# Kernel optimization log

Hardware: AMD Instinct MI355X
Metric: run time of the kernel (lower is better)

Reference implementation:

```python
import jax, jax.numpy as jnp
from jax import lax
import numpy as np

D_MODEL = 1024
BATCH = 16
SEQ = 256
DEPTH = 4
DEC_BATCH = 4
DEC_SEQ = 4096
PAST_LEN = 256

GRID_W = 64
HEAD_DIM = 64
GLA_HEADS = 4
GLA_DK = 64
GLA_DV = 64
GLA_GATE_RANK = 16
GLA_TAU = 16.0
GLA_CHUNK = 64
SWA_Q_HEADS = 4
SWA_KV_HEADS = 2
SWA_REP = SWA_Q_HEADS // SWA_KV_HEADS
SWA_WINDOW = 128
SWA_BLOCK = 128
FNET_GROUPS = 4
FNET_GROUP_CH = 64
MLA_HEADS = 4
MLA_Q_RANK = 256
MLA_KV_RANK = 128
MLA_NOPE = 64
MLA_ROPE = 32
MLA_V = 64
D_FF = 2816
FFN_RES = 0.5
N_MOD = 9
ROPE_BASE = 10000.0
EPS = 1e-6
Q_BLOCK = 128
NEG_INF = -1e30

IN_SIZES = (
    GLA_HEADS * GLA_DK, GLA_HEADS * GLA_DK, GLA_HEADS * GLA_DV, GLA_HEADS * GLA_DV,
    GLA_GATE_RANK, GLA_GATE_RANK,
    SWA_Q_HEADS * HEAD_DIM, SWA_KV_HEADS * HEAD_DIM, SWA_KV_HEADS * HEAD_DIM,
    FNET_GROUPS * FNET_GROUP_CH,
    MLA_Q_RANK, MLA_KV_RANK, MLA_ROPE,
)
D_IN = sum(IN_SIZES)
MIX_WIDTH = GLA_HEADS * GLA_DV + SWA_Q_HEADS * HEAD_DIM + FNET_GROUPS * FNET_GROUP_CH + MLA_HEADS * MLA_V


def _rmsnorm(x, g):
    xf = x.astype(jnp.float32)
    y = xf * lax.rsqrt(jnp.mean(xf * xf, axis=-1, keepdims=True) + EPS)
    return (y * g.astype(jnp.float32)).astype(x.dtype)


def _split_cols(z):
    offs = np.cumsum(IN_SIZES)[:-1].tolist()
    return jnp.split(z, offs, axis=-1)


def _split_heads(z, n_heads):
    b, s, _ = z.shape
    return z.reshape(b, s, n_heads, -1).transpose(0, 2, 1, 3)


def _merge_heads(z):
    b, h, s, d = z.shape
    return z.transpose(0, 2, 1, 3).reshape(b, s, h * d)


def _rope_1d(x, pos):
    dim = x.shape[-1]
    inv = ROPE_BASE ** (-jnp.arange(0, dim, 2, dtype=jnp.float32) / dim)
    ang = pos[:, None] * inv[None, :]
    cos, sin = jnp.cos(ang), jnp.sin(ang)
    x1, x2 = jnp.split(x.astype(jnp.float32), 2, axis=-1)
    return jnp.concatenate([x1 * cos - x2 * sin, x2 * cos + x1 * sin], axis=-1).astype(x.dtype)


def _rope_axial(x):
    t = jnp.arange(x.shape[-2])
    rows = (t // GRID_W).astype(jnp.float32)
    cols = (t % GRID_W).astype(jnp.float32)
    half = x.shape[-1] // 2
    return jnp.concatenate([_rope_1d(x[..., :half], rows), _rope_1d(x[..., half:], cols)], axis=-1)


def _softmax_with_sink(s, sink):
    if sink is None:
        return jax.nn.softmax(s, axis=-1)
    sk = sink.astype(jnp.float32).reshape(sink.shape + (1,) * (s.ndim - 3))[None]
    m = jnp.maximum(jnp.max(s, axis=-1, keepdims=True), sk)
    e = jnp.exp(s - m)
    return e / (jnp.sum(e, axis=-1, keepdims=True) + jnp.exp(sk - m))


def _dense_attention(q, k, v, sink=None):
    b, g, r, sq, d = q.shape
    nq = sq // Q_BLOCK
    scale = d ** -0.5
    qb = jnp.moveaxis(q.reshape(b, g, r, nq, Q_BLOCK, d), 3, 0)

    def one_block(qblk):
        s = jnp.einsum("bgrqd,bgkd->bgrqk", qblk, k).astype(jnp.float32) * scale
        p = _softmax_with_sink(s, sink)
        return jnp.einsum("bgrqk,bgkd->bgrqd", p.astype(v.dtype), v)

    o = lax.map(one_block, qb)
    return jnp.moveaxis(o, 0, 3).reshape(b, g, r, sq, v.shape[-1])


def _window_attention(q, k, v, k_ctx, v_ctx, sink):
    b, g, r, s, d = q.shape
    nb = s // SWA_BLOCK
    kw_len = 3 * SWA_BLOCK

    def bands(t):
        tb = jnp.pad(t, ((0, 0), (0, 0), (SWA_BLOCK, SWA_BLOCK), (0, 0))).reshape(b, g, nb + 2, SWA_BLOCK, t.shape[-1])
        return jnp.concatenate([tb[:, :, :-2], tb[:, :, 1:-1], tb[:, :, 2:]], axis=3)

    kw, vw = bands(k), bands(v)
    qb = q.reshape(b, g, r, nb, SWA_BLOCK, d)
    scale = d ** -0.5
    s_loc = jnp.einsum("bgrnqd,bgnkd->bgrnqk", qb, kw).astype(jnp.float32) * scale
    s_ctx = jnp.einsum("bgrnqd,bgcd->bgrnqc", qb, k_ctx).astype(jnp.float32) * scale
    qpos = jnp.arange(nb)[:, None, None] * SWA_BLOCK + jnp.arange(SWA_BLOCK)[None, :, None]
    kpos = jnp.arange(nb)[:, None, None] * SWA_BLOCK - SWA_BLOCK + jnp.arange(kw_len)[None, None, :]
    valid = (jnp.abs(qpos - kpos) <= SWA_WINDOW) & (kpos >= 0) & (kpos < s)
    s_loc = jnp.where(valid, s_loc, NEG_INF)
    p = _softmax_with_sink(jnp.concatenate([s_loc, s_ctx], axis=-1), sink).astype(v.dtype)
    o = (jnp.einsum("bgrnqk,bgnkd->bgrnqd", p[..., :kw_len], vw)
         + jnp.einsum("bgrnqc,bgcd->bgrnqd", p[..., kw_len:], v_ctx))
    return o.reshape(b, g, r, s, d)


def _gla_scan(q, k, v, log_a, s0):
    b, h, s, _ = q.shape
    dv = v.shape[-1]
    n = s // GLA_CHUNK

    def chunks(t):
        return jnp.moveaxis(t.astype(jnp.float32).reshape(b, h, n, GLA_CHUNK, t.shape[-1]), 2, 0)

    causal = jnp.tril(jnp.ones((GLA_CHUNK, GLA_CHUNK), dtype=bool))

    def step(state, inp):
        qc, kc, vc, ac = inp
        cum = jnp.cumsum(ac, axis=-2)
        last = cum[..., -1:, :]
        q_dec = qc * jnp.exp(cum)
        k_inv = kc * jnp.exp(-cum)
        att = jnp.where(causal, jnp.einsum("bhid,bhjd->bhij", q_dec, k_inv), 0.0)
        o = jnp.einsum("bhij,bhjv->bhiv", att, vc) + jnp.einsum("bhid,bhdv->bhiv", q_dec, state)
        state = (jnp.exp(last)[..., 0, :, None] * state
                 + jnp.einsum("bhjd,bhjv->bhdv", kc * jnp.exp(last - cum), vc))
        return state, o

    state, o = lax.scan(step, s0.astype(jnp.float32), (chunks(q), chunks(k), chunks(v), chunks(log_a)))
    return jnp.moveaxis(o, 0, 2).reshape(b, h, s, dv), state


def _gla_mixer(q, k, v, r, a_f, a_b, lp, s0_f, s0_b):
    qh = _split_heads(q, GLA_HEADS) * (GLA_DK ** -0.5)
    kh = _split_heads(k, GLA_HEADS)
    vh = _split_heads(v, GLA_HEADS)

    def log_decay(a, i):
        logit = (a @ lp["gla_w_gate"][i] + lp["gla_b_gate"][i]).astype(jnp.float32)
        return _split_heads(jax.nn.log_sigmoid(logit) / GLA_TAU, GLA_HEADS)

    def flip(t):
        return jnp.flip(t, axis=2)

    o_f, st_f = _gla_scan(qh, kh, vh, log_decay(a_f, 0), s0_f)
    o_b, st_b = _gla_scan(flip(qh), flip(kh), flip(vh), flip(log_decay(a_b, 1)), s0_b)
    o = _rmsnorm(o_f + flip(o_b), lp["gla_g_out"]).astype(r.dtype)
    return _merge_heads(o) * jax.nn.silu(r), st_f, st_b


def _fourier_mix(z):
    b, s, _ = z.shape
    zg = z.astype(jnp.float32).reshape(b, s, FNET_GROUPS, FNET_GROUP_CH)
    y = jnp.fft.fft2(zg, axes=(1, 3), norm="ortho").real
    return y.reshape(b, s, FNET_GROUPS * FNET_GROUP_CH).astype(z.dtype)


def _mla_expand(c_kv, w_kv_b):
    b, s, _ = c_kv.shape
    kv = (c_kv @ w_kv_b).reshape(b, s, MLA_HEADS, MLA_NOPE + MLA_V).transpose(0, 2, 1, 3)
    return kv[..., :MLA_NOPE], kv[..., MLA_NOPE:]


def _token_mix(h, lp, ctx):
    b, s, _ = h.shape
    latent = ctx is not None
    (q_g, k_g, v_g, r_g, a_f, a_b, q_s, k_s, v_s, z_f, q_a, kv_a, k_r) = _split_cols(h @ lp["w_in"])

    if latent:
        s0_f, s0_b = ctx["gla"][:, 0], ctx["gla"][:, 1]
    else:
        s0_f = jnp.zeros((b, GLA_HEADS, GLA_DK, GLA_DV), jnp.float32)
        s0_b = s0_f
    o_gla, st_f, st_b = _gla_mixer(q_g, k_g, v_g, r_g, a_f, a_b, lp, s0_f, s0_b)

    qs = _split_heads(q_s, SWA_Q_HEADS)
    ks = _split_heads(k_s, SWA_KV_HEADS)
    vs = _split_heads(v_s, SWA_KV_HEADS)
    sink = lp["swa_sink"].reshape(SWA_KV_HEADS, SWA_REP)
    if latent:
        qs = _rope_axial(qs).reshape(b, SWA_KV_HEADS, SWA_REP, s, HEAD_DIM)
        o_swa = _window_attention(qs, _rope_axial(ks), vs, ctx["swa_k"], ctx["swa_v"], sink)
    else:
        o_swa = _dense_attention(qs.reshape(b, SWA_KV_HEADS, SWA_REP, s, HEAD_DIM), ks, vs, sink)
    o_swa = _merge_heads(o_swa.reshape(b, SWA_Q_HEADS, s, HEAD_DIM))

    o_fft = _fourier_mix(z_f)

    c_kv = _rmsnorm(kv_a, lp["mla_g_kv"])
    q_m = (_rmsnorm(q_a, lp["mla_g_q"]) @ lp["mla_w_q_b"]).reshape(b, s, MLA_HEADS, MLA_NOPE + MLA_ROPE).transpose(0, 2, 1, 3)
    k_nope, v_m = _mla_expand(c_kv, lp["mla_w_kv_b"])
    k_rope = k_r[:, None]
    if latent:
        q_m = jnp.concatenate([q_m[..., :MLA_NOPE], _rope_axial(q_m[..., MLA_NOPE:])], axis=-1)
        k_rope = _rope_axial(k_rope)
    k_m = jnp.concatenate([k_nope, jnp.broadcast_to(k_rope, (b, MLA_HEADS, s, MLA_ROPE))], axis=-1)
    if latent:
        c_len = ctx["mla_ckv"].shape[1]
        kc_nope, v_c = _mla_expand(ctx["mla_ckv"], lp["mla_w_kv_b"])
        k_c = jnp.concatenate([kc_nope, jnp.broadcast_to(ctx["mla_kr"][:, None], (b, MLA_HEADS, c_len, MLA_ROPE))], axis=-1)
        k_m = jnp.concatenate([k_c, k_m], axis=2)
        v_m = jnp.concatenate([v_c, v_m], axis=2)
    o_mla = _merge_heads(_dense_attention(q_m[:, :, None], k_m, v_m)[:, :, 0])

    out = jnp.concatenate([o_gla, o_swa, o_fft, o_mla], axis=-1) @ lp["w_out"]
    if latent:
        return out, None
    new_ctx = (jnp.stack([st_f, st_b], axis=1),
               k_s.reshape(b, s, SWA_KV_HEADS, HEAD_DIM),
               v_s.reshape(b, s, SWA_KV_HEADS, HEAD_DIM),
               c_kv, k_r)
    return out, new_ctx


def _swiglu(h, lp, i):
    return (jax.nn.silu(h @ lp["ffn_gate"][i]) * (h @ lp["ffn_up"][i])) @ lp["ffn_down"][i]


def _layer(x, mod, lp, ctx):
    sh1, sc1, gt1, sh2, sc2, gt2, sh3, sc3, gt3 = jnp.split(mod[:, None, :].astype(x.dtype), N_MOD, axis=-1)
    g = lp["g_norm"]
    h = _rmsnorm(x, g[0]) * (1 + sc1) + sh1
    x = x + FFN_RES * gt1 * _rmsnorm(_swiglu(h, lp, 0), g[1])
    h = _rmsnorm(x, g[2]) * (1 + sc2) + sh2
    o, new_ctx = _token_mix(h, lp, ctx)
    x = x + gt2 * _rmsnorm(o, g[3])
    h = _rmsnorm(x, g[4]) * (1 + sc3) + sh3
    x = x + FFN_RES * gt3 * _rmsnorm(_swiglu(h, lp, 1), g[5])
    return x, new_ctx

# ... rest of the reference not shown
```

## Files before the change

kernel.hip:

```cpp
#include <hip/hip_runtime.h>
#include <hip/hip_cooperative_groups.h>
#include <cstdio>
#include <cstdint>
namespace cg = cooperative_groups;

#ifndef MULTI_LAUNCH
#define MULTI_LAUNCH 0
#endif

#define DI __device__ __forceinline__
typedef unsigned short bf16_t;
typedef short bf16x8 __attribute__((ext_vector_type(8)));
typedef short bf16x4 __attribute__((ext_vector_type(4)));
typedef float f32x16 __attribute__((ext_vector_type(16)));
typedef unsigned u32x4 __attribute__((ext_vector_type(4)));
typedef unsigned u32x2 __attribute__((ext_vector_type(2)));
#define MFMA32(a, b, c) __builtin_amdgcn_mfma_f32_32x32x16_bf16((a), (b), (c), 0, 0, 0)

constexpr int NT = 256, NW = NT / 64;
constexpr int DM = 1024, M_CTX = 4096, M_LAT = 16384, M_TOT = 20480, M_EXT = 21504;
constexpr int DFF = 2816, DIN = 2240;
constexpr float EPS = 1e-6f;
constexpr int SMEM_BYTES = 60 * 1024;
constexpr int PITCH = 72;
constexpr int ZQG = 0, ZKG = 256, ZVG = 512, ZRG = 768, ZAF = 1024, ZQS = 1056, ZKS = 1312, ZVS = 1440, ZF = 1568, ZQA = 1824, ZKVA = 2080, ZKR = 2208;
constexpr size_t O_YP = 0, O_YS = 4194304, O_ST = 20971520, O_SK = 23068672, O_SV = 25165824, O_CKV = 27262976, O_KR = 29360128;

struct Params {
  const float *x_prompt, *x_sample, *c, *state_gla, *cache_swa_k, *cache_swa_v, *cache_mla_ckv, *cache_mla_krope, *c_ctx,
      *w_mod, *b_mod, *g_norm, *w_gate, *w_up, *w_down, *w_in, *gla_w_gate, *gla_b_gate, *gla_g_out, *swa_sink, *mla_g_q,
      *mla_g_kv, *w_qb, *w_kvb, *w_out;
  float* out;
  float *X, *F, *MOD, *ROPE_S, *ROPE_M, *GLA_B, *GLA_DL;
  bf16_t *H, *TWL, *TWC, *WGU, *WD, *WIN, *WOUT, *WQB, *WKVB, *ACT, *Z, *QS, *KS, *VS, *CKV, *QLAT, *KR, *QM, *KV, *ABTL,
      *ABTC, *GLA_S, *MIX;
};

constexpr size_t al256(size_t x) { return (x + 255) & ~(size_t)255; }
constexpr size_t OFF_X = 0;
constexpr size_t OFF_H = OFF_X + al256((size_t)M_TOT * DM * 4);
constexpr size_t OFF_MOD = OFF_H + al256((size_t)M_TOT * DM * 2);
constexpr size_t OFF_ROPE_S = OFF_MOD + al256((size_t)4 * 5 * 9216 * 4);
constexpr size_t OFF_ROPE_M = OFF_ROPE_S + al256(64 * 16 * 2 * 4);
constexpr size_t OFF_TWL = OFF_ROPE_M + al256(64 * 8 * 2 * 4);
constexpr size_t OFF_TWC = OFF_TWL + al256((size_t)4096 * 8192 * 2);
constexpr size_t OFF_WGU = OFF_TWC + al256((size_t)256 * 512 * 2);
constexpr size_t OFF_WD = OFF_WGU + al256((size_t)2 * 5632 * 1024 * 2);
constexpr size_t OFF_WIN = OFF_WD + al256((size_t)2 * 1024 * DFF * 2);
constexpr size_t OFF_WOUT = OFF_WIN + al256((size_t)2304 * 1024 * 2);
constexpr size_t OFF_WQB = OFF_WOUT + al256((size_t)1024 * 1024 * 2);
constexpr size_t OFF_WKVB = OFF_WQB + al256((size_t)384 * 256 * 2);
constexpr size_t OFF_Z = OFF_WKVB + al256((size_t)512 * 128 * 2);
constexpr size_t OFF_QS = OFF_Z + al256((size_t)M_TOT * DIN * 2);
constexpr size_t OFF_KS = OFF_QS + al256((size_t)M_TOT * 256 * 2);
constexpr size_t OFF_VS = OFF_KS + al256((size_t)M_EXT * 128 * 2);
constexpr size_t OFF_CKV = OFF_VS + al256((size_t)M_EXT * 128 * 2);
constexpr size_t OFF_QLAT = OFF_CKV + al256((size_t)M_EXT * 128 * 2);
constexpr size_t OFF_KR = OFF_QLAT + al256((size_t)M_TOT * 256 * 2);
constexpr size_t OFF_QM = OFF_KR + al256((size_t)M_EXT * 32 * 2);
constexpr size_t OFF_KV = OFF_QM + al256((size_t)M_TOT * 384 * 2);
constexpr size_t OFF_ABTL = OFF_KV + al256((size_t)M_EXT * 512 * 2);
constexpr size_t OFF_ABTC = OFF_ABTL + al256((size_t)4 * 256 * 8192 * 2);
constexpr size_t OFF_GLA_B = OFF_ABTC + al256((size_t)16 * 256 * 512 * 2);
constexpr size_t OFF_GLA_DL = OFF_GLA_B + al256((size_t)2560 * 4096 * 4);
constexpr size_t OFF_GLA_S = OFF_GLA_DL + al256((size_t)2560 * 64 * 4);
constexpr size_t OFF_MIX = OFF_GLA_S + al256((size_t)2560 * 4096 * 2);
constexpr size_t OFF_BAR = OFF_MIX + al256((size_t)M_TOT * 1024 * 2);
constexpr size_t OFF_END0 = OFF_BAR + al256(16384);
constexpr size_t OFF_ACTEND = OFF_QS + al256((size_t)M_TOT * DFF * 2);
constexpr size_t WS_NEED = OFF_END0 > OFF_ACTEND ? OFF_END0 : OFF_ACTEND;
struct PArg { const float* in[25]; float* out; unsigned char* ws; };
DI Params make_params(const PArg& a) {
  Params p;
  p.x_prompt = a.in[0];
  p.x_sample = a.in[1];
  p.c = a.in[2];
  p.state_gla = a.in[3];
  p.cache_swa_k = a.in[4];
  p.cache_swa_v = a.in[5];
  p.cache_mla_ckv = a.in[6];
  p.cache_mla_krope = a.in[7];
  p.c_ctx = a.in[8];
  p.w_mod = a.in[9];
  p.b_mod = a.in[10];
  p.g_norm = a.in[11];
  p.w_gate = a.in[12];
  p.w_up = a.in[13];
  p.w_down = a.in[14];
  p.w_in = a.in[15];
  p.gla_w_gate = a.in[16];
  p.gla_b_gate = a.in[17];
  p.gla_g_out = a.in[18];
  p.swa_sink = a.in[19];
  p.mla_g_q = a.in[20];
  p.mla_g_kv = a.in[21];
  p.w_qb = a.in[22];
  p.w_kvb = a.in[23];
  p.w_out = a.in[24];
  p.out = a.out;
  p.X = (float*)(a.ws + OFF_X);
  p.H = (bf16_t*)(a.ws + OFF_H);
  p.MOD = (float*)(a.ws + OFF_MOD);
  p.ROPE_S = (float*)(a.ws + OFF_ROPE_S);
  p.ROPE_M = (float*)(a.ws + OFF_ROPE_M);
  p.TWL = (bf16_t*)(a.ws + OFF_TWL);
  p.TWC = (bf16_t*)(a.ws + OFF_TWC);
  p.WGU = (bf16_t*)(a.ws + OFF_WGU);
  p.WD = (bf16_t*)(a.ws + OFF_WD);
  p.WIN = (bf16_t*)(a.ws + OFF_WIN);
  p.WOUT = (bf16_t*)(a.ws + OFF_WOUT);
  p.WQB = (bf16_t*)(a.ws + OFF_WQB);
  p.WKVB = (bf16_t*)(a.ws + OFF_WKVB);
  p.Z = (bf16_t*)(a.ws + OFF_Z);
  p.QS = (bf16_t*)(a.ws + OFF_QS);
  p.KS = (bf16_t*)(a.ws + OFF_KS);
  p.VS = (bf16_t*)(a.ws + OFF_VS);
  p.CKV = (bf16_t*)(a.ws + OFF_CKV);
  p.QLAT = (bf16_t*)(a.ws + OFF_QLAT);
  p.KR = (bf16_t*)(a.ws + OFF_KR);
  p.QM = (bf16_t*)(a.ws + OFF_QM);
  p.KV = (bf16_t*)(a.ws + OFF_KV);
  p.ABTL = (bf16_t*)(a.ws + OFF_ABTL);
  p.ABTC = (bf16_t*)(a.ws + OFF_ABTC);
  p.GLA_B = (float*)(a.ws + OFF_GLA_B);
  p.GLA_DL = (float*)(a.ws + OFF_GLA_DL);
  p.GLA_S = (bf16_t*)(a.ws + OFF_GLA_S);
  p.MIX = (bf16_t*)(a.ws + OFF_MIX);
  p.F = (float*)(a.ws + OFF_Z);
  p.ACT = (bf16_t*)(a.ws + OFF_QS);
  return p;
}

DI int ltid() { int t = __builtin_amdgcn_workitem_id_x(); asm volatile("" : "+v"(t)); return t; }
DI int lbid() { int t = __builtin_amdgcn_workgroup_id_x(); asm volatile("" : "+s"(t)); return t; }
DI bf16_t f2bf(float x) { unsigned u = __float_as_uint(x); u += 0x7fffu + ((u >> 16) & 1u); return (bf16_t)(u >> 16); }
DI float bf2f(bf16_t b) { return __uint_as_float(((unsigned)b) << 16); }
DI unsigned pack2(float a, float b) { return (unsigned)f2bf(a) | ((unsigned)f2bf(b) << 16); }
DI float wave_sum(float v) {
#pragma unroll
  for (int o = 32; o > 0; o >>= 1) v += __shfl_xor(v, o);
  return v;
}
DI float silu_f(float x) { return x / (1.f + __expf(-x)); }
DI int crow(int r, int h) { return (r & 3) + 8 * (r >> 2) + 4 * h; }


#define XB_TMO      128
#define XB_XCNT(j)  (256  + 64 * (j))
#define XB_XSUB(j)  (1280 + 64 * (j))
#define XB_XGEN(j)  (2304 + 64 * (j))
#define XB_TOP      3328
#define XB_TOPGEN   3392
#define XCD_BAR_WORDS 3456
#define XB_SPIN_CAP (1u << 22)
#define LAS __attribute__((address_space(3)))
DI unsigned xb_ld(unsigned* p) { return __hip_atomic_load(p, __ATOMIC_RELAXED, __HIP_MEMORY_SCOPE_AGENT); }
DI unsigned xb_add(unsigned* p, unsigned v) { return __hip_atomic_fetch_add(p, v, __ATOMIC_RELAXED, __HIP_MEMORY_SCOPE_AGENT); }
DI unsigned xb_xcc_id() { return (unsigned)__builtin_amdgcn_s_getreg((3 << 11) | 20) & 0xFu; }
#define XB_SPIN(cond, bar) do { unsigned _sp = 0; while (cond) { __builtin_amdgcn_s_sleep(1); \
    if ((++_sp & 255u) == 0u) { if (xb_ld(&(bar)[XB_TMO])) break; if (_sp > XB_SPIN_CAP) { atomicAdd(&(bar)[XB_TMO], 1u); break; } } } } while (0)
struct XcdBarrier { unsigned* bar; unsigned x; volatile LAS unsigned* st; };
DI XcdBarrier xcd_barrier_post(unsigned* bar, volatile LAS unsigned* st) {
  XcdBarrier b; b.bar = bar; b.x = xb_xcc_id(); b.st = st;
  if (threadIdx.x == 0) (void)xb_add(&bar[XB_XCNT(b.x)], 1u);
  return b;
}
DI void xcd_barrier_complete(unsigned* bar, unsigned x, unsigned& nloc, unsigned& nx) {
  const unsigned G = gridDim.x * gridDim.y * gridDim.z;
  unsigned sum, cnt, mine, sp = 0u;
  for (;;) {
    sum = 0u; cnt = 0u; mine = 0u;
#pragma unroll
    for (unsigned j = 0; j < 16; ++j) { const unsigned c = xb_ld(&bar[XB_XCNT(j)]); sum += c; cnt += (c > 0u) ? 1u : 0u; mine = (j == x) ? c : mine; }
    if (sum == G) break;
    __builtin_amdgcn_s_sleep(1);
    if ((++sp & 255u) == 0u) { if (xb_ld(&bar[XB_TMO])) break; if (sp > XB_SPIN_CAP) { atomicAdd(&bar[XB_TMO], 1u); break; } }
  }
  nloc = mine > 0u ? mine : 1u; nx = cnt > 0u ? cnt : 1u;
}
DI void xcd_barrier(const XcdBarrier& b) {
  asm volatile("s_waitcnt vmcnt(0)" ::: "memory");
  __syncthreads();
// ... 534 lines not shown
  gla_seq_info(sqg, grp, b, head, dir, S, base);
  const int row0 = dir ? base + S - 1 - 64 * c : base + 64 * c, rstep = dir ? -1 : 1;
  f32x16 cum; float last;
  gla_cum(p, l, head, dir, row0, rstep, sa, qt, cum, last);
  unsigned kw[8], vw[8];
#pragma unroll
  for (int j = 0; j < 8; ++j) {
    float kv[2], vv[2];
#pragma unroll
    for (int q = 0; q < 2; ++q) {
      const int ii = 2 * j + q, i = quarter * 16 + ii;
      const bf16_t* z = p.Z + (size_t)(row0 + i * rstep) * DIN;
      kv[q] = bf2f(z[ZKG + head * 64 + dk]) * expf(last - cum[ii]);
      vv[q] = bf2f(z[ZVG + head * 64 + dk]);
    }
    kw[j] = pack2(kv[0], kv[1]); vw[j] = pack2(vv[0], vv[1]);
  }
  *(uint4*)(kdT + dk * PITCH + quarter * 16) = make_uint4(kw[0], kw[1], kw[2], kw[3]);
  *(uint4*)(kdT + dk * PITCH + quarter * 16 + 8) = make_uint4(kw[4], kw[5], kw[6], kw[7]);
  *(uint4*)(vT + dk * PITCH + quarter * 16) = make_uint4(vw[0], vw[1], vw[2], vw[3]);
  *(uint4*)(vT + dk * PITCH + quarter * 16 + 8) = make_uint4(vw[4], vw[5], vw[6], vw[7]);
  if (quarter == 0) p.GLA_DL[(size_t)ci * 64 + dk] = expf(last);
  __syncthreads();
  const int wr = wid >> 1, wc = wid & 1;
  f32x16 acc;
#pragma unroll
  for (int i = 0; i < 16; ++i) acc[i] = 0.f;
#pragma unroll
  for (int ks = 0; ks < 4; ++ks) {
    const bf16x8 a = *(const bf16x8*)(kdT + (wr * 32 + l31) * PITCH + ks * 16 + h * 8);
    const bf16x8 bb = *(const bf16x8*)(vT + (wc * 32 + l31) * PITCH + ks * 16 + h * 8);
    acc = MFMA32(a, bb, acc);
  }
  float* Bc = p.GLA_B + (size_t)ci * 4096;
#pragma unroll
  for (int i = 0; i < 16; ++i) Bc[(wr * 32 + crow(i, h)) * 64 + wc * 32 + l31] = acc[i];
}

DI void gla_pass_b(const Params& p, int l, int sqg) {
  const int tid = ltid(), dv = tid >> 2, dk0 = (tid & 3) * 16;
  int grp, b, head, dir, S, base;
  gla_seq_info(sqg, grp, b, head, dir, S, base);
  const int nch = S >> 6;
  const int ci0 = grp ? sqg * 64 : 2048 + (sqg - 32) * 4;
  f32x16 s;
  if (grp) {
    const float* s0 = p.state_gla + ((((size_t)b * 4 + l) * 2 + dir) * 4 + head) * 4096;
#pragma unroll
    for (int j = 0; j < 16; ++j) s[j] = s0[(dk0 + j) * 64 + dv];
  } else {
#pragma unroll
    for (int j = 0; j < 16; ++j) s[j] = 0.f;
  }
  for (int c = 0; c < nch; ++c) {
    const size_t ci = ci0 + c;
    unsigned w[8];
#pragma unroll
    for (int j = 0; j < 8; ++j) w[j] = pack2(s[2 * j], s[2 * j + 1]);
    bf16_t* Sd = p.GLA_S + ci * 4096 + dv * 64 + dk0;
    *(uint4*)Sd = make_uint4(w[0], w[1], w[2], w[3]);
    *(uint4*)(Sd + 8) = make_uint4(w[4], w[5], w[6], w[7]);
    const float* Bc = p.GLA_B + ci * 4096;
    const float* dl = p.GLA_DL + ci * 64;
#pragma unroll
    for (int j = 0; j < 16; ++j) s[j] = dl[dk0 + j] * s[j] + Bc[(dk0 + j) * 64 + dv];
  }
  if (!grp) {
    float* so = p.out + O_ST + ((((size_t)b * 4 + l) * 2 + dir) * 4 + head) * 4096;
#pragma unroll
    for (int j = 0; j < 16; ++j) so[(dk0 + j) * 64 + dv] = s[j];
  }
}

DI void gla_pass_c(const Params& p, int l, int item, unsigned char* smem) {
  float* sa = (float*)smem;
  float* qt = sa + 1024;
  bf16_t* qd = (bf16_t*)(qt + 256);
  bf16_t* ki = qd + 64 * PITCH;
  bf16_t* vT = ki + 64 * PITCH;
  bf16_t* stT = vT + 64 * PITCH;
  float* osum = (float*)(stT + 64 * PITCH);
  const int tid = ltid(), lane = tid & 63, wid = tid >> 6, dk = tid & 63, quarter = tid >> 6, l31 = lane & 31, h = lane >> 5;
  int grp, b, head, c, S, base, nch;
  if (item < 1024) { grp = 1; b = item >> 8; head = (item >> 6) & 3; c = item & 63; S = 4096; base = M_CTX + b * 4096; nch = 64; }
  else { const int it = item - 1024; grp = 0; b = it >> 4; head = (it >> 2) & 3; c = it & 3; S = 256; base = b * 256; nch = 4; }
  const int wd = wid >> 1, wp = wid & 1;
  for (int dir = 0; dir < 2; ++dir) {
    const int cs = dir ? nch - 1 - c : c;
    const int sq = b * 8 + head * 2 + dir;
    const size_t ci = grp ? (size_t)sq * 64 + cs : 2048 + (size_t)sq * 4 + cs;
    const int row0 = dir ? base + S - 1 - 64 * cs : base + 64 * cs, rstep = dir ? -1 : 1;
    f32x16 cum; float last;
    gla_cum(p, l, head, dir, row0, rstep, sa, qt, cum, last);
    unsigned vw[8];
#pragma unroll
    for (int j = 0; j < 8; ++j) {
      float vv[2];
#pragma unroll
      for (int q = 0; q < 2; ++q) {
        const int ii = 2 * j + q, i = quarter * 16 + ii;
        const bf16_t* z = p.Z + (size_t)(row0 + i * rstep) * DIN;
        const float e = expf(cum[ii]);
        qd[i * PITCH + dk] = f2bf(bf2f(z[ZQG + head * 64 + dk]) * 0.125f * e);
        ki[i * PITCH + dk] = f2bf(bf2f(z[ZKG + head * 64 + dk]) / e);
        vv[q] = bf2f(z[ZVG + head * 64 + dk]);
      }
      vw[j] = pack2(vv[0], vv[1]);
    }
    *(uint4*)(vT + dk * PITCH + quarter * 16) = make_uint4(vw[0], vw[1], vw[2], vw[3]);
    *(uint4*)(vT + dk * PITCH + quarter * 16 + 8) = make_uint4(vw[4], vw[5], vw[6], vw[7]);
    {
      const bf16_t* Sg = p.GLA_S + ci * 4096;
      for (int e = tid; e < 512; e += NT) { const int r = e >> 3, cc = (e & 7) * 8; *(uint4*)(stT + r * PITCH + cc) = *(const uint4*)(Sg + r * 64 + cc); }
    }
    __syncthreads();
    f32x16 acco;
#pragma unroll
    for (int i = 0; i < 16; ++i) acco[i] = 0.f;
// ... 27 lines not shown
        acco = MFMA32(vf.v, pf.v, acco);
      }
    }
    {
      const int i = wp * 32 + l31, tl = dir ? 63 - i : i;
#pragma unroll
      for (int r = 0; r < 16; ++r) {
        float* o = osum + tl * 65 + wd * 32 + crow(r, h);
        if (dir) *o += acco[r]; else *o = acco[r];
      }
    }
  }
  __syncthreads();
  const float g = p.gla_g_out[l * 64 + lane];
  for (int t = wid; t < 64; t += NW) {
    const float v = osum[t * 65 + lane];
    const float rs = rsqrtf(wave_sum(v * v) * (1.f / 64.f) + EPS);
    const int row = base + 64 * c + t;
    const float rg = bf2f(p.Z[(size_t)row * DIN + ZRG + head * 64 + lane]);
    p.MIX[(size_t)row * 1024 + head * 64 + lane] = f2bf(v * rs * g * silu_f(rg));
  }
}

struct AttnJob {
  const bf16_t* Q; int ldq;
  const bf16_t* K1; int ldk1;
  const bf16_t* K2; int ldk2;
  const bf16_t* V; int ldv;
  int ctx_row0, nctx;
  int loc_row0, loc_pos0, nloc;
  int qrow0, qpos0;
  int window;
  float scale; int has_sink; float sink;
  bf16_t* O; int ldo;
};
template <int DQ>
DI void attn_block(const AttnJob& jb, unsigned char* smem) {
  constexpr int NKS = DQ / 16, KP = DQ + 8, NCH = DQ / 8;
  bf16_t* sK = (bf16_t*)smem;
  bf16_t* sVt = sK + 64 * KP;
  const int tid = ltid(), lane = tid & 63, wid = tid >> 6, l31 = lane & 31, h = lane >> 5;
  const int qr = jb.qrow0 + wid * 32 + l31;
  bf16x8 qf[NKS];
#pragma unroll
  for (int ks = 0; ks < NKS; ++ks) qf[ks] = *(const bf16x8*)(jb.Q + (size_t)qr * jb.ldq + ks * 16 + h * 8);
  const int qpos = jb.qpos0 + wid * 32 + l31;
  f32x16 o[2];
#pragma unroll
  for (int d = 0; d < 2; ++d)
#pragma unroll
    for (int i = 0; i < 16; ++i) o[d][i] = 0.f;
  float m = -1e30f, lsum = 0.f;
  const int nt = jb.nctx + jb.nloc;
  for (int t = 0; t < nt; ++t) {
    int krow, kpos0; bool masked;
    if (t < jb.nctx) { krow = jb.ctx_row0 + 64 * t; kpos0 = 0; masked = false; }
    else { kpos0 = jb.loc_pos0 + 64 * (t - jb.nctx); krow = jb.loc_row0 + kpos0; masked = jb.window > 0; }
    __syncthreads();
    for (int ch = tid; ch < 64 * NCH; ch += NT) {
      const int key = ch / NCH, dc = ch % NCH;
      uint4 v;
      if (dc < 8) v = *(const uint4*)(jb.K1 + (size_t)(krow + key) * jb.ldk1 + dc * 8);
      else v = *(const uint4*)(jb.K2 + (size_t)(krow + key) * jb.ldk2 + (dc - 8) * 8);
      *(uint4*)(sK + key * KP + dc * 8) = v;
    }
    for (int ch = tid; ch < 512; ch += NT) {
      const int key = ch & 63, dc = ch >> 6;
      const uint4 v = *(const uint4*)(jb.V + (size_t)(krow + key) * jb.ldv + dc * 8);
      const unsigned uu[4] = {v.x, v.y, v.z, v.w};
#pragma unroll
      for (int j = 0; j < 4; ++j) {
        sVt[(dc * 8 + 2 * j) * PITCH + key] = (bf16_t)(uu[j] & 0xffffu);
        sVt[(dc * 8 + 2 * j + 1) * PITCH + key] = (bf16_t)(uu[j] >> 16);
      }
    }
    __syncthreads();
    f32x16 st[2];
#pragma unroll
    for (int kb = 0; kb < 2; ++kb) {
#pragma unroll
      for (int i = 0; i < 16; ++i) st[kb][i] = 0.f;
#pragma unroll
      for (int ks = 0; ks < NKS; ++ks) {
        const bf16x8 a = *(const bf16x8*)(sK + (kb * 32 + l31) * KP + ks * 16 + h * 8);
        st[kb] = MFMA32(a, qf[ks], st[kb]);
      }
    }
    float mx = -1e30f;
#pragma unroll
    for (int kb = 0; kb < 2; ++kb)
#pragma unroll
      for (int i = 0; i < 16; ++i) {
        float s = st[kb][i] * jb.scale;
        if (masked) {
          const int kp = kpos0 + kb * 32 + crow(i, h);
          const int d = qpos - kp;
          if (d > jb.window || d < -jb.window) s = -1e30f;
        }
        st[kb][i] = s;
        mx = fmaxf(mx, s);
      }
    mx = fmaxf(mx, __shfl_xor(mx, 32));
    const float mn = fmaxf(m, mx);
    const float alpha = __expf(m - mn);
    m = mn;
    float ps = 0.f;
#pragma unroll
    for (int kb = 0; kb < 2; ++kb)
#pragma unroll
      for (int i = 0; i < 16; ++i) { const float pv = __expf(st[kb][i] - mn); st[kb][i] = pv; ps += pv; }
    lsum = lsum * alpha + ps;
#pragma unroll
    for (int d = 0; d < 2; ++d)
#pragma unroll
      for (int i = 0; i < 16; ++i) o[d][i] *= alpha;
#pragma unroll
    for (int kb = 0; kb < 2; ++kb)
#pragma unroll
      for (int s = 0; s < 2; ++s) {
        union { bf16x8 v; unsigned u[4]; } pf;
#pragma unroll
        for (int j = 0; j < 4; ++j) pf.u[j] = pack2(st[kb][8 * s + 2 * j], st[kb][8 * s + 2 * j + 1]);
#pragma unroll
        for (int d = 0; d < 2; ++d) {
          union { bf16x8 v; bf16x4 hlf[2]; } vf;
          vf.hlf[0] = *(const bf16x4*)(sVt + (d * 32 + l31) * PITCH + kb * 32 + 16 * s + 4 * h);
          vf.hlf[1] = *(const bf16x4*)(sVt + (d * 32 + l31) * PITCH + kb * 32 + 16 * s + 8 + 4 * h);
          o[d] = MFMA32(vf.v, pf.v, o[d]);
        }
// ... 3 lines not shown
  float inv;
  if (jb.has_sink) {
    const float mf = fmaxf(m, jb.sink);
    const float corr = __expf(m - mf);
    inv = corr / (lsum * corr + __expf(jb.sink - mf));
  } else inv = 1.f / lsum;
  bf16_t* orow = jb.O + (size_t)qr * jb.ldo;
#pragma unroll
  for (int d = 0; d < 2; ++d)
#pragma unroll
    for (int g = 0; g < 4; ++g) {
      uint2 w;
      w.x = pack2(o[d][4 * g] * inv, o[d][4 * g + 1] * inv);
      w.y = pack2(o[d][4 * g + 2] * inv, o[d][4 * g + 3] * inv);
      *(uint2*)(orow + d * 32 + 8 * g + 4 * h) = w;
    }
}

DI void mla_item(const Params& p, int l, int grp, int it, unsigned char* smem) {
  AttnJob j;
  int b, head, qb;
  if (grp) { b = it >> 7; head = (it >> 5) & 3; qb = it & 31; } else { b = it >> 3; head = (it >> 1) & 3; qb = it & 1; }
  const int base = grp ? M_CTX + b * 4096 : b * 256;
  j.Q = p.QM + head * 96; j.ldq = 384;
  j.K1 = p.KV + head * 128; j.ldk1 = 512; j.K2 = p.KR; j.ldk2 = 32; j.V = p.KV + head * 128 + 64; j.ldv = 512;
  j.ctx_row0 = M_TOT + b * 256; j.nctx = grp ? 4 : 0;
  j.loc_row0 = base; j.loc_pos0 = 0; j.nloc = grp ? 64 : 4;
  j.qrow0 = base + qb * 128; j.qpos0 = qb * 128; j.window = 0;
  j.scale = 0.10206207261596577f; j.has_sink = 0; j.sink = 0.f;
  j.O = p.MIX + 768 + head * 64; j.ldo = 1024;
  attn_block<96>(j, smem);
}
DI void swa_item(const Params& p, int l, int grp, int it, unsigned char* smem) {
  AttnJob j;
  int b, hq, qb;
  if (grp) { b = it >> 7; hq = (it >> 5) & 3; qb = it & 31; } else { b = it >> 3; hq = (it >> 1) & 3; qb = it & 1; }
  const int base = grp ? M_CTX + b * 4096 : b * 256;
  const int g = hq >> 1;
  j.Q = p.QS + hq * 64; j.ldq = 256;
  j.K1 = p.KS + g * 64; j.ldk1 = 128; j.K2 = p.KS; j.ldk2 = 128; j.V = p.VS + g * 64; j.ldv = 128;
  j.ctx_row0 = M_TOT + b * 256; j.nctx = grp ? 4 : 0;
  if (grp) {
    const int lo = qb > 0 ? (qb - 1) * 128 : 0, hi = qb < 31 ? (qb + 2) * 128 : 4096;
    j.loc_pos0 = lo; j.nloc = (hi - lo) >> 6; j.window = 128;
  } else { j.loc_pos0 = 0; j.nloc = 4; j.window = 0; }
  j.loc_row0 = base;
  j.qrow0 = base + qb * 128; j.qpos0 = qb * 128;
  j.scale = 1.0f;
  j.has_sink = 1; j.sink = p.swa_sink[l * 4 + hq];
  j.O = p.MIX + 256 + hq * 64; j.ldo = 1024;
  attn_block<64>(j, smem);
}

DI void phase_gemm_gu(const Params& p, int i, unsigned char* smem) {
  EpiGateUp epi{p.ACT};
  const bf16_t* W = p.WGU + (size_t)i * 5632 * 1024;
  for (int t = lbid(); t < 160 * 44; t += gridDim.x) { const int tm = t / 44, tn = t % 44; gemm_tile(p.H, 1024, W, 1024, 1024, tm * 128, tn * 128, smem, epi); }
}
DI void phase_gemm_down(const Params& p, int i, unsigned char* smem) {
  EpiF32 epi{p.F, 1024};
  const bf16_t* W = p.WD + (size_t)i * 1024 * DFF;
  for (int t = lbid(); t < 160 * 8; t += gridDim.x) { const int tm = t / 8, tn = t % 8; gemm_tile(p.ACT, DFF, W, DFF, DFF, tm * 128, tn * 128, smem, epi); }
}
DI void phase_gemm_win(const Params& p, int l, unsigned char* smem) {
  EpiWin epi{p.Z, p.out, l};
  for (int t = lbid(); t < 160 * 18; t += gridDim.x) { const int tm = t / 18, tn = t % 18; gemm_tile(p.H, 1024, p.WIN, 1024, 1024, tm * 128, tn * 128, smem, epi); }
}
DI void phase_gemm_wout(const Params& p, unsigned char* smem) {
  EpiF32 epi{p.F, 1024};
  for (int t = lbid(); t < 160 * 8; t += gridDim.x) { const int tm = t / 8, tn = t % 8; gemm_tile(p.MIX, 1024, p.WOUT, 1024, 1024, tm * 128, tn * 128, smem, epi); }
}
DI void phase_prep(const Params& p, int l, unsigned char* smem) {
  for (int t = lbid(); t < 672 + 2560; t += gridDim.x) {
    if (t < 672) prep_item(p, l, t, smem); else gla_pass_a(p, l, t - 672, smem);
  }
}
DI void phase_qkv(const Params& p, int l, unsigned char* smem) {
  EpiQm eq{p.QM, p.ROPE_M};
  EpiBf16 ekv{p.KV, 512, 1.f, 512};
  for (int t = lbid(); t < 160 + 480 + 672; t += gridDim.x) {
    if (t < 160) gla_pass_b(p, l, t);
    else if (t < 640) { const int u = t - 160, tm = u / 3, tn = u % 3; gemm_tile(p.QLAT, 256, p.WQB, 256, 256, tm * 128, tn * 128, smem, eq); }
    else { const int u = t - 640, tm = u >> 2, tn = u & 3; gemm_tile(p.CKV, 128, p.WKVB, 128, 128, tm * 128, tn * 128, smem, ekv); }
  }
}
DI void phase_mixers(const Params& p, int l, unsigned char* smem) {
  for (int t = lbid(); t < 2880; t += gridDim.x) {
    if (t < 512) mla_item(p, l, 1, t, smem);
    else if (t < 768) {
      const int u = t - 512, b = u >> 6, tm = (u >> 1) & 31, tn = u & 1;
      EpiBf16 e{p.MIX + (size_t)(M_CTX + b * 4096) * 1024 + 512, 1024, 1.f / 512.f, 256};
      gemm_tile(p.TWL, 8192, p.ABTL + (size_t)b * 256 * 8192, 8192, 8192, tm * 128, tn * 128, smem, e);
    } else if (t < 1280) swa_item(p, l, 1, t - 768, smem);
    else if (t < 2304) gla_pass_c(p, l, t - 1280, smem);
    else if (t < 2432) mla_item(p, l, 0, t - 2304, smem);
    else if (t < 2560) swa_item(p, l, 0, t - 2432, smem);
    else if (t < 2624) {
      const int u = t - 2560, b = u >> 2, tm = (u >> 1) & 1, tn = u & 1;
      EpiBf16 e{p.MIX + (size_t)(b * 256) * 1024 + 512, 1024, 1.f / 128.f, 256};
      gemm_tile(p.TWC, 512, p.ABTC + (size_t)b * 256 * 512, 512, 512, tm * 128, tn * 128, smem, e);
    } else gla_pass_c(p, l, 1024 + (t - 2624), smem);
  }
}

#ifndef PROBE_DBL
#define PROBE_DBL 0
#endif
#define DBL(bit) (((PROBE_DBL) >> (bit)) & 1)
#ifndef ONLY_J
#define ONLY_J -1
#endif
#define EN(x) (ONLY_J < 0 || ONLY_J == (x))
constexpr int N_PHASES = 50;
#define MKP const PArg* kq = kp; asm volatile("" : "+s"(kq)); const Params p = make_params(*kq)
DI void run_phase(const PArg* kp, int ph, unsigned char* smem) {
  if (ph == 0) { if (EN(100)) { MKP; phase_init(p, smem); } return; }
  if (ph == 49) {
    MKP;
    EwArgs a{p.X, p.X + (size_t)M_CTX * DM, p.out + O_YP, p.out + O_YS, p.F, 3, 8, 5, 0.5f, 0, 0, 0, 0, 0};
    if (EN(101)) phase_ew(p, a);
    return;
  }
  const int l = (ph - 1) / 12, j = (ph - 1) % 12;
  switch (j) {
    case 0: if (EN(0)) {
      MKP; float* Xl = p.X + (size_t)M_CTX * DM;
      convert_layer(p, l, smem);
      if (l == 0) { EwArgs a{p.x_prompt, p.x_sample, p.X, Xl, nullptr, 0, 0, 0, 0.f, 1, 0, 1, 0, 0}; phase_ew(p, a); }
      else { EwArgs a{p.X, Xl, p.X, Xl, p.F, l - 1, 8, 5, 0.5f, 1, l, 1, 0, 0}; phase_ew(p, a); }
    } break;
    case 1: if (EN(1)) { MKP; phase_gemm_gu(p, 0, smem); if (DBL(0)) { phase_gemm_gu(p, 0, smem); } } break;
    case 2: if (EN(2)) { MKP; phase_gemm_down(p, 0, smem); if (DBL(0)) { phase_gemm_down(p, 0, smem); } } break;
    case 3: if (EN(3)) {
      MKP; float* Xl = p.X + (size_t)M_CTX * DM;
      if (l == 0) { EwArgs a{p.x_prompt, p.x_sample, p.X, Xl, p.F, l, 2, 1, 0.5f, 1, l, 4, 3, 2}; phase_ew(p, a); }
      else { EwArgs a{p.X, Xl, p.X, Xl, p.F, l, 2, 1, 0.5f, 1, l, 4, 3, 2}; phase_ew(p, a); }
    } break;
    case 4: if (EN(4)) { MKP; phase_gemm_win(p, l, smem); if (DBL(0)) { phase_gemm_win(p, l, smem); } } break;
    case 5: if (EN(5)) { MKP; phase_prep(p, l, smem); if (DBL(2)) { phase_prep(p, l, smem); } } break;
    case 6: if (EN(6)) { MKP; phase_qkv(p, l, smem); if (DBL(2)) { phase_qkv(p, l, smem); } } break;
    case 7: if (EN(7)) { MKP; phase_mixers(p, l, smem); if (DBL(1)) { phase_mixers(p, l, smem); } } break;
    case 8: if (EN(8)) { MKP; phase_gemm_wout(p, smem); if (DBL(0)) { phase_gemm_wout(p, smem); } } break;
    case 9: if (EN(9)) { MKP; float* Xl = p.X + (size_t)M_CTX * DM; EwArgs a{p.X, Xl, p.X, Xl, p.F, l, 5, 3, 1.0f, 1, l, 7, 6, 4}; phase_ew(p, a); } break;
    case 10: if (EN(10)) { MKP; phase_gemm_gu(p, 1, smem); if (DBL(0)) { phase_gemm_gu(p, 1, smem); } } break;
    case 11: if (EN(11)) { MKP; phase_gemm_down(p, 1, smem); if (DBL(0)) { phase_gemm_down(p, 1, smem); } } break;
  }
}

__global__ void __launch_bounds__(NT, 2) fwd_kernel(PArg pa, int ph_lo, int ph_hi) {
  __shared__ __attribute__((aligned(16))) unsigned char smem[SMEM_BYTES];
  const PArg* kp = (const PArg*)__builtin_amdgcn_kernarg_segment_ptr();
#if MULTI_LAUNCH
  for (int ph = ph_lo; ph < ph_hi; ++ph) run_phase(kp, ph, smem);
#else
  cg::grid_group grid = cg::this_grid();
  __shared__ uint4 xb_words;
  if (threadIdx.x == 0) xb_words = make_uint4(0u, 0u, 0u, 0u);
  __syncthreads();
  const XcdBarrier xb = xcd_barrier_post((unsigned*)(pa.ws + OFF_BAR), (volatile LAS unsigned*)&xb_words);
  for (int ph = ph_lo; ph < ph_hi; ++ph) {
    run_phase(kp, ph, smem);
    if (ph + 1 < ph_hi) { if (ph == ph_lo) grid.sync(); else xcd_barrier(xb); }
  }
#endif
}

extern "C" void kernel_launch(void* const* d_in, const int* in_sizes, int n_in, void* d_out, int out_size, void* d_ws, size_t ws_size,
                              hipStream_t stream) {
  PArg p{};
  for (int i = 0; i < 25; ++i) p.in[i] = (const float*)d_in[i];
  p.out = (float*)d_out;
  p.ws = (unsigned char*)d_ws;
  if (WS_NEED > ws_size) { fprintf(stderr, "workspace too small: need %zu have %zu\n", (size_t)WS_NEED, ws_size); return; }
#if MULTI_LAUNCH
  for (int ph = 0; ph < N_PHASES; ++ph) hipLaunchKernelGGL(fwd_kernel, dim3(512), dim3(NT), 0, stream, p, ph, ph + 1);
#else
  static int grid_blocks = 0;
  if (!grid_blocks) {
    int dev = 0, cus = 0, per_cu = 0;
    hipGetDevice(&dev);
    hipDeviceGetAttribute(&cus, hipDeviceAttributeMultiprocessorCount, dev);
    hipOccupancyMaxActiveBlocksPerMultiprocessor(&per_cu, fwd_kernel, NT, 0);
    if (per_cu > 2) per_cu = 2;
    grid_blocks = cus * per_cu;
  }
  hipMemsetAsync((unsigned char*)d_ws + OFF_BAR, 0, 16384, stream);
  int lo = 0, hi = N_PHASES;
  void* args[] = {&p, &lo, &hi};
  hipError_t e = hipLaunchCooperativeKernel((void*)fwd_kernel, dim3(grid_blocks), dim3(NT), args, 0, stream);
  if (e != hipSuccess) fprintf(stderr, "cooperative launch failed: %s (grid %d)\n", hipGetErrorString(e), grid_blocks);
#endif
}
```

Before: 11.52 ms.

## Prefetch attention and GLA-scan loads, swizzle GEMM tile order, mark pointers global

Several independent changes. Kernel arguments are reinterpreted as address-space-1 pointers so the compiler can emit global rather than flat memory ops. The GLA state scan and the attention K/V staging now register-prefetch the next chunk's data while the current one is processed. GEMM phases map tiles through an XCD-aware swizzle that groups 8 row-tiles per column band for better L2 reuse, and the large DFT GEMM tile order is permuted the same way. Costs are extra registers, which may lower occupancy, and some blocks idling in the swizzled loops.

```diff
diff --git a/kernel.hip b/kernel.hip
--- a/kernel.hip
+++ b/kernel.hip
@@ -70,64 +70,67 @@
 constexpr size_t OFF_ACTEND = OFF_QS + al256((size_t)M_TOT * DFF * 2);
 constexpr size_t WS_NEED = OFF_END0 > OFF_ACTEND ? OFF_END0 : OFF_ACTEND;
 struct PArg { const float* in[25]; float* out; unsigned char* ws; };
-DI Params make_params(const PArg& a) {
+#define GAS __attribute__((address_space(1)))
+struct PArgG { GAS const float* in[25]; GAS float* out; GAS unsigned char* ws; };
+DI Params make_params(const PArg& a0) {
+  const PArgG& a = *(const PArgG*)&a0;
   Params p;
-  p.x_prompt = a.in[0];
-  p.x_sample = a.in[1];
-  p.c = a.in[2];
-  p.state_gla = a.in[3];
-  p.cache_swa_k = a.in[4];
-  p.cache_swa_v = a.in[5];
-  p.cache_mla_ckv = a.in[6];
-  p.cache_mla_krope = a.in[7];
-  p.c_ctx = a.in[8];
-  p.w_mod = a.in[9];
-  p.b_mod = a.in[10];
-  p.g_norm = a.in[11];
-  p.w_gate = a.in[12];
-  p.w_up = a.in[13];
-  p.w_down = a.in[14];
-  p.w_in = a.in[15];
-  p.gla_w_gate = a.in[16];
-  p.gla_b_gate = a.in[17];
-  p.gla_g_out = a.in[18];
-  p.swa_sink = a.in[19];
-  p.mla_g_q = a.in[20];
-  p.mla_g_kv = a.in[21];
-  p.w_qb = a.in[22];
-  p.w_kvb = a.in[23];
-  p.w_out = a.in[24];
-  p.out = a.out;
-  p.X = (float*)(a.ws + OFF_X);
-  p.H = (bf16_t*)(a.ws + OFF_H);
-  p.MOD = (float*)(a.ws + OFF_MOD);
-  p.ROPE_S = (float*)(a.ws + OFF_ROPE_S);
-  p.ROPE_M = (float*)(a.ws + OFF_ROPE_M);
-  p.TWL = (bf16_t*)(a.ws + OFF_TWL);
-  p.TWC = (bf16_t*)(a.ws + OFF_TWC);
-  p.WGU = (bf16_t*)(a.ws + OFF_WGU);
-  p.WD = (bf16_t*)(a.ws + OFF_WD);
-  p.WIN = (bf16_t*)(a.ws + OFF_WIN);
-  p.WOUT = (bf16_t*)(a.ws + OFF_WOUT);
-  p.WQB = (bf16_t*)(a.ws + OFF_WQB);
-  p.WKVB = (bf16_t*)(a.ws + OFF_WKVB);
-  p.Z = (bf16_t*)(a.ws + OFF_Z);
-  p.QS = (bf16_t*)(a.ws + OFF_QS);
-  p.KS = (bf16_t*)(a.ws + OFF_KS);
-  p.VS = (bf16_t*)(a.ws + OFF_VS);
-  p.CKV = (bf16_t*)(a.ws + OFF_CKV);
-  p.QLAT = (bf16_t*)(a.ws + OFF_QLAT);
-  p.KR = (bf16_t*)(a.ws + OFF_KR);
-  p.QM = (bf16_t*)(a.ws + OFF_QM);
-  p.KV = (bf16_t*)(a.ws + OFF_KV);
-  p.ABTL = (bf16_t*)(a.ws + OFF_ABTL);
-  p.ABTC = (bf16_t*)(a.ws + OFF_ABTC);
-  p.GLA_B = (float*)(a.ws + OFF_GLA_B);
-  p.GLA_DL = (float*)(a.ws + OFF_GLA_DL);
-  p.GLA_S = (bf16_t*)(a.ws + OFF_GLA_S);
-  p.MIX = (bf16_t*)(a.ws + OFF_MIX);
-  p.F = (float*)(a.ws + OFF_Z);
-  p.ACT = (bf16_t*)(a.ws + OFF_QS);
+  p.x_prompt = (const float*)a.in[0];
+  p.x_sample = (const float*)a.in[1];
+  p.c = (const float*)a.in[2];
+  p.state_gla = (const float*)a.in[3];
+  p.cache_swa_k = (const float*)a.in[4];
+  p.cache_swa_v = (const float*)a.in[5];
+  p.cache_mla_ckv = (const float*)a.in[6];
+  p.cache_mla_krope = (const float*)a.in[7];
+  p.c_ctx = (const float*)a.in[8];
+  p.w_mod = (const float*)a.in[9];
+  p.b_mod = (const float*)a.in[10];
+  p.g_norm = (const float*)a.in[11];
+  p.w_gate = (const float*)a.in[12];
+  p.w_up = (const float*)a.in[13];
+  p.w_down = (const float*)a.in[14];
+  p.w_in = (const float*)a.in[15];
+  p.gla_w_gate = (const float*)a.in[16];
+  p.gla_b_gate = (const float*)a.in[17];
+  p.gla_g_out = (const float*)a.in[18];
+  p.swa_sink = (const float*)a.in[19];
+  p.mla_g_q = (const float*)a.in[20];
+  p.mla_g_kv = (const float*)a.in[21];
+  p.w_qb = (const float*)a.in[22];
+  p.w_kvb = (const float*)a.in[23];
+  p.w_out = (const float*)a.in[24];
+  p.out = (float*)a.out;
+  p.X = (float*)(GAS float*)(a.ws + OFF_X);
+  p.H = (bf16_t*)(GAS bf16_t*)(a.ws + OFF_H);
+  p.MOD = (float*)(GAS float*)(a.ws + OFF_MOD);
+  p.ROPE_S = (float*)(GAS float*)(a.ws + OFF_ROPE_S);
+  p.ROPE_M = (float*)(GAS float*)(a.ws + OFF_ROPE_M);
+  p.TWL = (bf16_t*)(GAS bf16_t*)(a.ws + OFF_TWL);
+  p.TWC = (bf16_t*)(GAS bf16_t*)(a.ws + OFF_TWC);
+  p.WGU = (bf16_t*)(GAS bf16_t*)(a.ws + OFF_WGU);
+  p.WD = (bf16_t*)(GAS bf16_t*)(a.ws + OFF_WD);
+  p.WIN = (bf16_t*)(GAS bf16_t*)(a.ws + OFF_WIN);
+  p.WOUT = (bf16_t*)(GAS bf16_t*)(a.ws + OFF_WOUT);
+  p.WQB = (bf16_t*)(GAS bf16_t*)(a.ws + OFF_WQB);
+  p.WKVB = (bf16_t*)(GAS bf16_t*)(a.ws + OFF_WKVB);
+  p.Z = (bf16_t*)(GAS bf16_t*)(a.ws + OFF_Z);
+  p.QS = (bf16_t*)(GAS bf16_t*)(a.ws + OFF_QS);
+  p.KS = (bf16_t*)(GAS bf16_t*)(a.ws + OFF_KS);
+  p.VS = (bf16_t*)(GAS bf16_t*)(a.ws + OFF_VS);
+  p.CKV = (bf16_t*)(GAS bf16_t*)(a.ws + OFF_CKV);
+  p.QLAT = (bf16_t*)(GAS bf16_t*)(a.ws + OFF_QLAT);
+  p.KR = (bf16_t*)(GAS bf16_t*)(a.ws + OFF_KR);
+  p.QM = (bf16_t*)(GAS bf16_t*)(a.ws + OFF_QM);
+  p.KV = (bf16_t*)(GAS bf16_t*)(a.ws + OFF_KV);
+  p.ABTL = (bf16_t*)(GAS bf16_t*)(a.ws + OFF_ABTL);
+  p.ABTC = (bf16_t*)(GAS bf16_t*)(a.ws + OFF_ABTC);
+  p.GLA_B = (float*)(GAS float*)(a.ws + OFF_GLA_B);
+  p.GLA_DL = (float*)(GAS float*)(a.ws + OFF_GLA_DL);
+  p.GLA_S = (bf16_t*)(GAS bf16_t*)(a.ws + OFF_GLA_S);
+  p.MIX = (bf16_t*)(GAS bf16_t*)(a.ws + OFF_MIX);
+  p.F = (float*)(GAS float*)(a.ws + OFF_Z);
+  p.ACT = (bf16_t*)(GAS bf16_t*)(a.ws + OFF_QS);
   return p;
 }
 
@@ -768,18 +771,29 @@
 #pragma unroll
     for (int j = 0; j < 16; ++j) s[j] = 0.f;
   }
+  f32x16 bn, dn;
+  {
+    const float* Bc = p.GLA_B + (size_t)ci0 * 4096; const float* dl = p.GLA_DL + (size_t)ci0 * 64;
+#pragma unroll
+    for (int j = 0; j < 16; ++j) { bn[j] = Bc[(dk0 + j) * 64 + dv]; dn[j] = dl[dk0 + j]; }
+  }
   for (int c = 0; c < nch; ++c) {
     const size_t ci = ci0 + c;
-    unsigned w[8];
-#pragma unroll
-    for (int j = 0; j < 8; ++j) w[j] = pack2(s[2 * j], s[2 * j + 1]);
+    const f32x16 bc = bn, dc = dn;
+    {
+      const size_t cn = ci0 + (c + 1 < nch ? c + 1 : c);
+      const float* Bc = p.GLA_B + cn * 4096; const float* dl = p.GLA_DL + cn * 64;
+#pragma unroll
+      for (int j = 0; j < 16; ++j) { bn[j] = Bc[(dk0 + j) * 64 + dv]; dn[j] = dl[dk0 + j]; }
+    }
+    u32x4 w0, w1;
+    w0[0] = pack2(s[0], s[1]); w0[1] = pack2(s[2], s[3]); w0[2] = pack2(s[4], s[5]); w0[3] = pack2(s[6], s[7]);
+    w1[0] = pack2(s[8], s[9]); w1[1] = pack2(s[10], s[11]); w1[2] = pack2(s[12], s[13]); w1[3] = pack2(s[14], s[15]);
     bf16_t* Sd = p.GLA_S + ci * 4096 + dv * 64 + dk0;
-    *(uint4*)Sd = make_uint4(w[0], w[1], w[2], w[3]);
-    *(uint4*)(Sd + 8) = make_uint4(w[4], w[5], w[6], w[7]);
-    const float* Bc = p.GLA_B + ci * 4096;
-    const float* dl = p.GLA_DL + ci * 64;
-#pragma unroll
-    for (int j = 0; j < 16; ++j) s[j] = dl[dk0 + j] * s[j] + Bc[(dk0 + j) * 64 + dv];
+    *(u32x4*)Sd = w0;
+    *(u32x4*)(Sd + 8) = w1;
+#pragma unroll
+    for (int j = 0; j < 16; ++j) s[j] = dc[j] * s[j] + bc[j];
   }
   if (!grp) {
     float* so = p.out + O_ST + ((((size_t)b * 4 + l) * 2 + dir) * 4 + head) * 4096;
@@ -913,29 +927,30 @@
     for (int i = 0; i < 16; ++i) o[d][i] = 0.f;
   float m = -1e30f, lsum = 0.f;
   const int nt = jb.nctx + jb.nloc;
+  const int kc0 = tid, kc1 = tid + NT, kc2 = tid + 2 * NT;
+  const int kk0 = kc0 / NCH, kd0 = kc0 % NCH, kk1 = kc1 / NCH, kd1 = kc1 % NCH, kk2 = kc2 / NCH, kd2 = kc2 % NCH;
+  const int vk0 = tid & 63, vd0 = tid >> 6, vd1 = (tid + NT) >> 6;
+  u32x4 kr0, kr1, kr2 = {0u, 0u, 0u, 0u}, vr0, vr1;
+#define ATT_KLD(key, dc, krow) ((dc) < 8 ? *(const u32x4*)(jb.K1 + (size_t)((krow) + (key)) * jb.ldk1 + (dc) * 8) \
+                                       : *(const u32x4*)(jb.K2 + (size_t)((krow) + (key)) * jb.ldk2 + ((dc) - 8) * 8))
+#define ATT_LOAD(tt) { const int kr_ = (tt) < jb.nctx ? jb.ctx_row0 + 64 * (tt) : jb.loc_row0 + jb.loc_pos0 + 64 * ((tt) - jb.nctx); \
+    kr0 = ATT_KLD(kk0, kd0, kr_); kr1 = ATT_KLD(kk1, kd1, kr_); if (NCH > 8) kr2 = ATT_KLD(kk2, kd2, kr_); \
+    vr0 = *(const u32x4*)(jb.V + (size_t)(kr_ + vk0) * jb.ldv + vd0 * 8); vr1 = *(const u32x4*)(jb.V + (size_t)(kr_ + vk0) * jb.ldv + vd1 * 8); }
+#define ATT_VST(v, dc) { _Pragma("unroll") for (int j = 0; j < 4; ++j) { \
+      sVt[((dc) * 8 + 2 * j) * PITCH + vk0] = (bf16_t)((v)[j] & 0xffffu); sVt[((dc) * 8 + 2 * j + 1) * PITCH + vk0] = (bf16_t)((v)[j] >> 16); } }
+  ATT_LOAD(0);
   for (int t = 0; t < nt; ++t) {
-    int krow, kpos0; bool masked;
-    if (t < jb.nctx) { krow = jb.ctx_row0 + 64 * t; kpos0 = 0; masked = false; }
-    else { kpos0 = jb.loc_pos0 + 64 * (t - jb.nctx); krow = jb.loc_row0 + kpos0; masked = jb.window > 0; }
+    int kpos0; bool masked;
+    if (t < jb.nctx) { kpos0 = 0; masked = false; }
+    else { kpos0 = jb.loc_pos0 + 64 * (t - jb.nctx); masked = jb.window > 0; }
     __syncthreads();
-    for (int ch = tid; ch < 64 * NCH; ch += NT) {
-      const int key = ch / NCH, dc = ch % NCH;
-      uint4 v;
-      if (dc < 8) v = *(const uint4*)(jb.K1 + (size_t)(krow + key) * jb.ldk1 + dc * 8);
-      else v = *(const uint4*)(jb.K2 + (size_t)(krow + key) * jb.ldk2 + (dc - 8) * 8);
-      *(uint4*)(sK + key * KP + dc * 8) = v;
-    }
-    for (int ch = tid; ch < 512; ch += NT) {
-      const int key = ch & 63, dc = ch >> 6;
-      const uint4 v = *(const uint4*)(jb.V + (size_t)(krow + key) * jb.ldv + dc * 8);
-      const unsigned uu[4] = {v.x, v.y, v.z, v.w};
-#pragma unroll
-      for (int j = 0; j < 4; ++j) {
-        sVt[(dc * 8 + 2 * j) * PITCH + key] = (bf16_t)(uu[j] & 0xffffu);
-        sVt[(dc * 8 + 2 * j + 1) * PITCH + key] = (bf16_t)(uu[j] >> 16);
-      }
-    }
+    *(u32x4*)(sK + kk0 * KP + kd0 * 8) = kr0;
+    *(u32x4*)(sK + kk1 * KP + kd1 * 8) = kr1;
+    if (NCH > 8) *(u32x4*)(sK + kk2 * KP + kd2 * 8) = kr2;
+    ATT_VST(vr0, vd0);
+    ATT_VST(vr1, vd1);
     __syncthreads();
+    { const int tn = t + 1 < nt ? t + 1 : t; ATT_LOAD(tn); }
     f32x16 st[2];
 #pragma unroll
     for (int kb = 0; kb < 2; ++kb) {
@@ -1045,23 +1060,31 @@
   attn_block<64>(j, smem);
 }
 
+DI bool tile_swz(int i, int nN, int T, int& tm, int& tn) {
+  const int bid = lbid(), slots = gridDim.x >> 3;
+  const int L = (i * 8 + (bid & 7)) * slots + (bid >> 3);
+  if (L >= T) return false;
+  const int pw = 8 * nN, pnl = L / pw, rem = L - pnl * pw;
+  tn = rem >> 3; tm = pnl * 8 + (rem & 7);
+  return true;
+}
 DI void phase_gemm_gu(const Params& p, int i, unsigned char* smem) {
   EpiGateUp epi{p.ACT};
   const bf16_t* W = p.WGU + (size_t)i * 5632 * 1024;
-  for (int t = lbid(); t < 160 * 44; t += gridDim.x) { const int tm = t / 44, tn = t % 44; gemm_tile(p.H, 1024, W, 1024, 1024, tm * 128, tn * 128, smem, epi); }
+  { int tm, tn; const int nit = (160 * 44 + gridDim.x - 1) / gridDim.x + 8; for (int i = 0; i < nit; ++i) if (tile_swz(i, 44, 160 * 44, tm, tn)) gemm_tile(p.H, 1024, W, 1024, 1024, tm * 128, tn * 128, smem, epi); }
 }
 DI void phase_gemm_down(const Params& p, int i, unsigned char* smem) {
   EpiF32 epi{p.F, 1024};
   const bf16_t* W = p.WD + (size_t)i * 1024 * DFF;
-  for (int t = lbid(); t < 160 * 8; t += gridDim.x) { const int tm = t / 8, tn = t % 8; gemm_tile(p.ACT, DFF, W, DFF, DFF, tm * 128, tn * 128, smem, epi); }
+  { int tm, tn; const int nit = (160 * 8 + gridDim.x - 1) / gridDim.x + 8; for (int i = 0; i < nit; ++i) if (tile_swz(i, 8, 160 * 8, tm, tn)) gemm_tile(p.ACT, DFF, W, DFF, DFF, tm * 128, tn * 128, smem, epi); }
 }
 DI void phase_gemm_win(const Params& p, int l, unsigned char* smem) {
   EpiWin epi{p.Z, p.out, l};
-  for (int t = lbid(); t < 160 * 18; t += gridDim.x) { const int tm = t / 18, tn = t % 18; gemm_tile(p.H, 1024, p.WIN, 1024, 1024, tm * 128, tn * 128, smem, epi); }
+  { int tm, tn; const int nit = (160 * 18 + gridDim.x - 1) / gridDim.x + 8; for (int i = 0; i < nit; ++i) if (tile_swz(i, 18, 160 * 18, tm, tn)) gemm_tile(p.H, 1024, p.WIN, 1024, 1024, tm * 128, tn * 128, smem, epi); }
 }
 DI void phase_gemm_wout(const Params& p, unsigned char* smem) {
   EpiF32 epi{p.F, 1024};
-  for (int t = lbid(); t < 160 * 8; t += gridDim.x) { const int tm = t / 8, tn = t % 8; gemm_tile(p.MIX, 1024, p.WOUT, 1024, 1024, tm * 128, tn * 128, smem, epi); }
+  { int tm, tn; const int nit = (160 * 8 + gridDim.x - 1) / gridDim.x + 8; for (int i = 0; i < nit; ++i) if (tile_swz(i, 8, 160 * 8, tm, tn)) gemm_tile(p.MIX, 1024, p.WOUT, 1024, 1024, tm * 128, tn * 128, smem, epi); }
 }
 DI void phase_prep(const Params& p, int l, unsigned char* smem) {
   for (int t = lbid(); t < 672 + 2560; t += gridDim.x) {
@@ -1081,7 +1104,7 @@
   for (int t = lbid(); t < 2880; t += gridDim.x) {
     if (t < 512) mla_item(p, l, 1, t, smem);
     else if (t < 768) {
-      const int u = t - 512, b = u >> 6, tm = (u >> 1) & 31, tn = u & 1;
+      const int u = t - 512, tm = (u & 7) + 8 * (u >> 6), rest = (u >> 3) & 7, b = rest >> 1, tn = rest & 1;
       EpiBf16 e{p.MIX + (size_t)(M_CTX + b * 4096) * 1024 + 512, 1024, 1.f / 512.f, 256};
       gemm_tile(p.TWL, 8192, p.ABTL + (size_t)b * 256 * 8192, 8192, 8192, tm * 128, tn * 128, smem, e);
     } else if (t < 1280) swa_item(p, l, 1, t - 768, smem);
@@ -1131,7 +1154,7 @@
     } break;
     case 4: if (EN(4)) { MKP; phase_gemm_win(p, l, smem); if (DBL(0)) { phase_gemm_win(p, l, smem); } } break;
     case 5: if (EN(5)) { MKP; phase_prep(p, l, smem); if (DBL(2)) { phase_prep(p, l, smem); } } break;
-    case 6: if (EN(6)) { MKP; phase_qkv(p, l, smem); if (DBL(2)) { phase_qkv(p, l, smem); } } break;
+    case 6: if (EN(6)) { MKP; phase_qkv(p, l, smem); if (DBL(3)) { phase_qkv(p, l, smem); } } break;
     case 7: if (EN(7)) { MKP; phase_mixers(p, l, smem); if (DBL(1)) { phase_mixers(p, l, smem); } } break;
     case 8: if (EN(8)) { MKP; phase_gemm_wout(p, smem); if (DBL(0)) { phase_gemm_wout(p, smem); } } break;
     case 9: if (EN(9)) { MKP; float* Xl = p.X + (size_t)M_CTX * DM; EwArgs a{p.X, Xl, p.X, Xl, p.F, l, 5, 3, 1.0f, 1, l, 7, 6, 4}; phase_ew(p, a); } break;
```

After: 10.26 ms. -11.0%, faster.
